# Performance work log

Hardware: AMD Instinct MI355X
Metric: run time of the kernel (lower is better)

## Reference

```python
"""Hybrid decoder layer: parallel head groups (Hymba-style) of multi-head latent attention
(DeepSeek-V3 style, low-rank compressed KV + decoupled rotary key) and a chunked causal
gMLP spatial-gating unit. Each branch is widened Mamba-style with a SiLU gate path.
Both branches read the same input, come from one combined input projection, are
concatenated over head groups and go through one output projection. Post-norm with
DeepNorm residual scaling: x <- LayerNorm(alpha * x + sublayer(x)).

Inputs:  x (BATCH, SEQ, D_MODEL) float32, positions (BATCH, SEQ) int32, weights.
Output:  (BATCH, SEQ, D_MODEL).
"""
import math
import jax, jax.numpy as jnp
from jax import lax
import numpy as np

D_MODEL = 1024
BATCH = 4
SEQ = 8192
DEPTH = 1

D_MIX = D_MODEL
MLA_HEADS = 8
MLA_NOPE = 64
MLA_ROPE = 32
MLA_V = 64
MLA_WIDTH = MLA_HEADS * MLA_V
Q_LORA = 256
KV_LORA = 128
ROPE_THETA = 10000.0
Q_BLOCK = 128
CHUNK = 128
G_HEADS = 8
G_WIDTH = D_MIX - MLA_WIDTH
G_HEAD_DIM = G_WIDTH // G_HEADS
D_IN = Q_LORA + KV_LORA + MLA_ROPE + MLA_WIDTH + 3 * G_WIDTH
DN_ALPHA = (2.0 * DEPTH) ** 0.25
DN_BETA = (8.0 * DEPTH) ** -0.25
EPS = 1e-5


def _rmsnorm(x, g):
    xf = x.astype(jnp.float32)
    y = xf * lax.rsqrt(jnp.mean(xf * xf, axis=-1, keepdims=True) + EPS)
    return (y * g.astype(jnp.float32)).astype(x.dtype)


def _layernorm(x, g, b):
    xf = x.astype(jnp.float32)
    mu = jnp.mean(xf, axis=-1, keepdims=True)
    var = jnp.mean(jnp.square(xf - mu), axis=-1, keepdims=True)
    y = (xf - mu) * lax.rsqrt(var + EPS)
    return (y * g.astype(jnp.float32) + b.astype(jnp.float32)).astype(x.dtype)


def _rope(t, positions):
    half = MLA_ROPE // 2
    inv_freq = 1.0 / (ROPE_THETA ** (jnp.arange(half, dtype=jnp.float32) / half))
    ang = positions.astype(jnp.float32)[..., None] * inv_freq
    cos = jnp.cos(ang)[:, :, None, :].astype(t.dtype)
    sin = jnp.sin(ang)[:, :, None, :].astype(t.dtype)
    t1, t2 = t[..., :half], t[..., half:]
    return jnp.concatenate([t1 * cos - t2 * sin, t1 * sin + t2 * cos], axis=-1)


def _causal_attention(q, k, v):
    b, s, h, dqk = q.shape
    dv = v.shape[-1]
    nb = s // Q_BLOCK
    scale = 1.0 / math.sqrt(dqk)
    qb = q.reshape(b, nb, Q_BLOCK, h, dqk).transpose(1, 0, 2, 3, 4)
    kpos = jnp.arange(s)

    def one_block(args):
        qi, i = args
        sc = jnp.einsum('bqhd,bkhd->bhqk', qi, k).astype(jnp.float32) * scale
        qpos = i * Q_BLOCK + jnp.arange(Q_BLOCK)
        mask = kpos[None, :] <= qpos[:, None]
        sc = jnp.where(mask[None, None], sc, -jnp.inf)
        p = jax.nn.softmax(sc, axis=-1).astype(v.dtype)
        return jnp.einsum('bhqk,bkhd->bqhd', p, v)

    o = lax.map(one_block, (qb, jnp.arange(nb)))
    return o.transpose(1, 0, 2, 3, 4).reshape(b, s, h, dv)


def setup_inputs(seed: int = 0) -> dict:
    key = jax.random.key(seed)
    ks = jax.random.split(key, 16)
    f32 = jnp.float32
    x = jax.random.normal(ks[0], (BATCH, SEQ, D_MODEL), f32)
    positions = jnp.broadcast_to(jnp.arange(SEQ, dtype=jnp.int32)[None, :], (BATCH, SEQ))
    w_in = jax.random.normal(ks[1], (D_MODEL, D_IN), f32) * D_MODEL ** -0.5
    q_norm_g = 1.0 + 0.02 * jax.random.normal(ks[2], (Q_LORA,), f32)
    w_uq = jax.random.normal(ks[3], (Q_LORA, MLA_HEADS * (MLA_NOPE + MLA_ROPE)), f32) * Q_LORA ** -0.5
    kv_norm_g = 1.0 + 0.02 * jax.random.normal(ks[4], (KV_LORA,), f32)
    w_ukv = jax.random.normal(ks[5], (KV_LORA, MLA_HEADS * (MLA_NOPE + MLA_V)), f32) * KV_LORA ** -0.5
    sgu_norm_g = 1.0 + 0.02 * jax.random.normal(ks[6], (G_WIDTH,), f32)
    sgu_norm_b = 0.02 * jax.random.normal(ks[7], (G_WIDTH,), f32)
    w_spatial = jax.random.normal(ks[8], (G_HEADS, CHUNK, CHUNK), f32) * CHUNK ** -0.5
    b_spatial = 1.0 + 0.02 * jax.random.normal(ks[9], (G_HEADS, CHUNK), f32)
    w_out = jax.random.normal(ks[10], (D_MIX, D_MODEL), f32) * (D_MIX ** -0.5) * DN_BETA
    ln_g = 1.0 + 0.02 * jax.random.normal(ks[11], (D_MODEL,), f32)
    ln_b = 0.02 * jax.random.normal(ks[12], (D_MODEL,), f32)
    return {"x": x, "positions": positions, "w_in": w_in, "q_norm_g": q_norm_g,
            "w_uq": w_uq, "kv_norm_g": kv_norm_g, "w_ukv": w_ukv,
            "sgu_norm_g": sgu_norm_g, "sgu_norm_b": sgu_norm_b,
            "w_spatial": w_spatial, "b_spatial": b_spatial, "w_out": w_out,
            "ln_g": ln_g, "ln_b": ln_b}


def _hybrid_mixer(h, positions, w_in, q_norm_g, w_uq, kv_norm_g, w_ukv,
                  sgu_norm_g, sgu_norm_b, w_spatial, b_spatial, w_out):
    b, s, _ = h.shape
    proj = jnp.einsum('bsd,de->bse', h, w_in)
    splits = np.cumsum([Q_LORA, KV_LORA, MLA_ROPE, MLA_WIDTH, G_WIDTH, G_WIDTH]).tolist()
    c_q, c_kv, k_rope, z_a, u, v = jnp.split(proj, splits, axis=-1)[:6]
    z_b = proj[..., splits[-1]:]

    q = jnp.einsum('bsr,re->bse', _rmsnorm(c_q, q_norm_g), w_uq)
    q = q.reshape(b, s, MLA_HEADS, MLA_NOPE + MLA_ROPE)
    q_nope, q_rope = q[..., :MLA_NOPE], _rope(q[..., MLA_NOPE:], positions)
    kv = jnp.einsum('bsr,re->bse', _rmsnorm(c_kv, kv_norm_g), w_ukv)
    kv = kv.reshape(b, s, MLA_HEADS, MLA_NOPE + MLA_V)
    k_nope, val = kv[..., :MLA_NOPE], kv[..., MLA_NOPE:]
    k_r = jnp.broadcast_to(_rope(k_rope[:, :, None, :], positions), (b, s, MLA_HEADS, MLA_ROPE))
    qf = jnp.concatenate([q_nope, q_rope], axis=-1)
    kf = jnp.concatenate([k_nope, k_r], axis=-1)
    attn = _causal_attention(qf, kf, val).reshape(b, s, MLA_WIDTH)
    out_a = attn * jax.nn.silu(z_a)

    u = jax.nn.gelu(u, approximate=False)
    v = _layernorm(jax.nn.gelu(v, approximate=False), sgu_norm_g, sgu_norm_b)
    nc = s // CHUNK
    vc = v.reshape(b, nc, CHUNK, G_HEADS, G_HEAD_DIM)
    causal = jnp.tril(jnp.ones((CHUNK, CHUNK), dtype=bool))
    w_s = jnp.where(causal[None], w_spatial, 0.0).astype(v.dtype)
    sv = jnp.einsum('hts,bcshd->bcthd', w_s, vc) + b_spatial.T[None, None, :, :, None]
    sgu = u * sv.reshape(b, s, G_WIDTH)
    out_b = sgu * jax.nn.silu(z_b)

    merged = jnp.concatenate([out_a, out_b], axis=-1)
    return jnp.einsum('bse,ed->bsd', merged, w_out)


def reference(x, positions, w_in, q_norm_g, w_uq, kv_norm_g, w_ukv,
              sgu_norm_g, sgu_norm_b, w_spatial, b_spatial, w_out, ln_g, ln_b):
    h = x
    for _ in range(DEPTH):
        y = _hybrid_mixer(h, positions, w_in, q_norm_g, w_uq, kv_norm_g, w_ukv,
                          sgu_norm_g, sgu_norm_b, w_spatial, b_spatial, w_out)
        h = _layernorm(DN_ALPHA * h + y, ln_g, ln_b)
    return h
```

## Files before the change

kernel.hip:

```cpp
#include <hip/hip_runtime.h>
#include <hip/hip_cooperative_groups.h>
#include <cstdio>
#include <cstdint>
namespace cg = cooperative_groups;
namespace pg8 {
#define PG8_LAS __attribute__((address_space(3)))
typedef unsigned short bf16_t;
typedef short bf16x8 __attribute__((ext_vector_type(8)));
typedef float f32x4 __attribute__((ext_vector_type(4)));
typedef unsigned u32x4 __attribute__((ext_vector_type(4)));
constexpr int BM = 256, BK = 64, HALF = 128, HTB = HALF * BK * 2  , STAGE_BYTES = 8 * HTB, NXCD = 8, WGM = 8;

__host__ __device__ __forceinline__ int lds_byte(int r, int c) { const int st = (r >> 4) * 2 + (c >> 5), rr = r & 15, cc = c & 31, ob = rr * 64 + cc * 2; return st * 1024 + (ob ^ (((ob >> 9) & 1) << 5)); }
__host__ __device__ __forceinline__ void stage_rc(int b, int& R, int& C) { const int st = b / 1024, sb = b % 1024, swz = sb ^ (((sb >> 9) & 1) << 5); R = (st >> 1) * 16 + swz / 64; C = (st & 1) * 32 + (swz % 64) / 2; }
__host__ __device__ __forceinline__ int perm32(int rho) { const int n = rho >> 4, i = rho & 15; return 8 * (i >> 2) + 4 * n + (i & 3); }

struct Unit { int pm, pn; };
struct Gemm { const bf16_t* A; const bf16_t* Bt; int M, N, K; };

struct StaticOrder {
    int nM, nN, nwg, G, c;
    __host__ __device__ void init(int M, int N, int G_, int c_) { nM = M / BM; nN = N / BM; nwg = nM * nN; G = G_; c = c_; }
    __host__ __device__ bool next(int i, Unit& u) const {
        const long L = (long)i * G + c; if (L >= nwg) return false;
// ... 110 lines not shown
            PG8_WAIT_V(8); PG8_WAIT_L(0); PG8_BAR; PG8_MMA(1, 0, At, B0); PG8_MMA(1, 1, At, B1); PG8_BAR; PG8_SCHED;
            PG8_LDB(B0, 1, 0); PG8_LDB(B1, 1, 1); PG8_SCHED; PG8_LDA(At, 1, 0); PG8_STAGE(PG8_SA(0, 1), a2 + hstep, voffA);
            PG8_WAIT_V(8); PG8_WAIT_L(0); PG8_BAR; PG8_MMA(0, 0, At, B0); PG8_MMA(0, 1, At, B1); PG8_BAR; PG8_SCHED;
            PG8_LDA(At, 1, 1); PG8_STAGE(PG8_SB(1, 0), b3, voffB); PG8_STAGE(PG8_SB(1, 1), b3 + hstep, voffB); PG8_STAGE(PG8_SA(1, 0), a3, voffA);
            PG8_WAIT_V(8); PG8_WAIT_L(0); PG8_BAR; PG8_MMA(1, 0, At, B0); PG8_MMA(1, 1, At, B1); PG8_BAR; PG8_SCHED;
            } else {
            PG8_LDB(B0, 0, 0); PG8_SCHED; PG8_LDA(At, 0, 0); PG8_STAGE(PG8_SA(1, 1), a1 + hstep, voffA);
            PG8_WAIT_L(8); PG8_BAR; PG8_WAIT_L(0); PG8_MMA(0, 0, At, B0); PG8_BAR; PG8_SCHED;
            PG8_LDB(B1, 0, 1); PG8_STAGE(PG8_SB(0, 0), b2, voffB);
            PG8_BAR; PG8_WAIT_L(0); PG8_MMA(0, 1, At, B1); PG8_BAR;
            PG8_LDA(At, 0, 1); PG8_STAGE(PG8_SA(0, 0), a2, voffA);
            PG8_BAR; PG8_WAIT_L(0); PG8_MMA(1, 0, At, B0); PG8_BAR; PG8_SCHED;
            PG8_STAGE(PG8_SB(0, 1), b2 + hstep, voffB);
            PG8_WAIT_V(6); PG8_BAR; PG8_MMA(1, 1, At, B1); PG8_BAR;
            PG8_LDB(B0, 1, 0); PG8_SCHED; PG8_LDA(At, 1, 0); PG8_STAGE(PG8_SA(0, 1), a2 + hstep, voffA);
            PG8_WAIT_L(8); PG8_BAR; PG8_WAIT_L(0); PG8_MMA(0, 0, At, B0); PG8_BAR; PG8_SCHED;
            PG8_LDB(B1, 1, 1); PG8_STAGE(PG8_SB(1, 0), b3, voffB);
            PG8_BAR; PG8_WAIT_L(0); PG8_MMA(0, 1, At, B1); PG8_BAR;
            PG8_LDA(At, 1, 1); PG8_STAGE(PG8_SA(1, 0), a3, voffA);
            PG8_BAR; PG8_WAIT_L(0); PG8_MMA(1, 0, At, B0); PG8_BAR; PG8_SCHED;
            PG8_STAGE(PG8_SB(1, 1), b3 + hstep, voffB);
            PG8_WAIT_V(6); PG8_BAR; PG8_MMA(1, 1, At, B1); PG8_BAR;
            }
        }
        if constexpr (ALIGN_EPI) { if (wr == 0) PG8_BAR; }
        if constexpr (!Epi::AFTER_DRAIN) { E(acc, cur, wr, wc, fr, fq); S.done(cur); }
        if (!has_next) break;
#pragma unroll
        for (int a = 0; a < 2; ++a)
#pragma unroll
            for (int b = 0; b < 2; ++b)
#pragma unroll
                for (int m = 0; m < 4; ++m)
#pragma unroll
                    for (int n = 0; n < 2; ++n) acc[a][b][m][n] = (f32x4){0.f, 0.f, 0.f, 0.f};
        cur = nxt; cA = nA; cB = nB; ++ui;
        if constexpr (ALIGN_EPI) { if (wr == 1) PG8_BAR; }
    }
    PG8_WAIT_V(0);
    if constexpr (!ALIGN_EPI) { if (wr == 0) PG8_BAR; }
    PG8_BAR;
    if constexpr (Epi::AFTER_DRAIN) { E.fused(acc, cur, wr, wc, fr, fq, lds, wid, lane); S.done(cur); }
#undef PG8_SA
#undef PG8_SB
#undef PG8_STAGE
#undef PG8_LDA
#undef PG8_LDB
#undef PG8_MMA
#undef PG8_WAIT_V
#undef PG8_WAIT_L
#undef PG8_BAR
#undef PG8_SCHED
}
}
#ifndef MK_SPLIT
#define MK_SPLIT 0
#endif
namespace mk {
#define LAS __attribute__((address_space(3)))
typedef unsigned short bf16_t;
typedef short bf16x8 __attribute__((ext_vector_type(8)));
typedef short s16x4 __attribute__((ext_vector_type(4)));
typedef float f32x4 __attribute__((ext_vector_type(4)));
typedef float f32x2 __attribute__((ext_vector_type(2)));
typedef float f32x16 __attribute__((ext_vector_type(16)));
typedef unsigned u32x4 __attribute__((ext_vector_type(4)));
typedef unsigned u32x2 __attribute__((ext_vector_type(2)));
using pg8::Unit;

constexpr int BATCH = 4, SEQ = 8192, DM = 1024, T = BATCH * SEQ, NH = 8;
constexpr int D_IN = 2464, N_IN = 2560;
constexpr float EPS = 1e-5f;
constexpr float DN_ALPHA = 1.189207115002721f;
constexpr float QSCALE = 0.10206207261596575f * 1.4426950408889634f;
constexpr int NWAVES = 8, NTHREADS = 512;

constexpr size_t MiB = 1u << 20;
constexpr size_t WS_WIN = 2 * MiB, WS_WUQ = 8 * MiB, WS_WUKV = 9 * MiB, WS_WOUT = 10 * MiB, WS_WSP = 12 * MiB;
constexpr size_t WS_SSQQ = 13 * MiB, WS_SSQKV = 13 * MiB + 512 * 1024, WS_VSTAT = 14 * MiB;
constexpr size_t WS_XB = 32 * MiB, WS_CQ = 96 * MiB, WS_CKV = 112 * MiB, WS_KR = 120 * MiB;
constexpr size_t WS_SZA = 128 * MiB, WS_GU = 160 * MiB, WS_GV = 192 * MiB, WS_SZB = 224 * MiB;
constexpr size_t WS_QN = 256 * MiB, WS_QR = 288 * MiB, WS_KN = 304 * MiB, WS_VV = 336 * MiB, WS_MG = 368 * MiB, WS_END = 432 * MiB;

constexpr int LDS_BYTES = 147456;

__device__ const float INVF[16] = {1.0f, 0.5623413324356079f, 0.3162277638912201f, 0.17782793939113617f, 0.10000000149011612f, 0.05623412877321243f,
    0.03162277862429619f, 0.017782794311642647f, 0.009999999776482582f, 0.005623413249850273f, 0.003162277862429619f, 0.0017782794311642647f,
    0.0010000000474974513f, 0.000562341301701963f, 0.0003162277862429619f, 0.00017782794020604342f};

__device__ __forceinline__ unsigned cvt2(float lo, float hi) { return pg8::cvt_pk_bf16(lo, hi); }
__device__ __forceinline__ u32x4 pack8(const f32x4 a, const f32x4 b) { u32x4 w; w.x = cvt2(a[0], a[1]); w.y = cvt2(a[2], a[3]); w.z = cvt2(b[0], b[1]); w.w = cvt2(b[2], b[3]); return w; }
__device__ __forceinline__ u32x2 pack4(const f32x4 a) { u32x2 w; w.x = cvt2(a[0], a[1]); w.y = cvt2(a[2], a[3]); return w; }
__device__ __forceinline__ float bf_lo(unsigned u) { return __uint_as_float(u << 16); }
__device__ __forceinline__ float bf_hi(unsigned u) { return __uint_as_float(u & 0xffff0000u); }
__device__ __forceinline__ f32x4 unpack4(const u32x2 w) { return (f32x4){bf_lo(w.x), bf_hi(w.x), bf_lo(w.y), bf_hi(w.y)}; }
__device__ __forceinline__ float silu_f(float x) { return x / (1.f + __expf(-x)); }
__device__ __forceinline__ f32x4 silu4(const f32x4 v) { return (f32x4){silu_f(v[0]), silu_f(v[1]), silu_f(v[2]), silu_f(v[3])}; }
__device__ __forceinline__ f32x4 gelu4(const f32x4 v) { const f32x2 a = pg8::gelu_pk((f32x2){v[0], v[1]}), b = pg8::gelu_pk((f32x2){v[2], v[3]}); return (f32x4){a.x, a.y, b.x, b.y}; }
__device__ __forceinline__ float sum4(const f32x4 v) { return (v[0] + v[1]) + (v[2] + v[3]); }
__device__ __forceinline__ float ssq4(const f32x4 v) { return (v[0] * v[0] + v[1] * v[1]) + (v[2] * v[2] + v[3] * v[3]); }
__device__ __forceinline__ float quad_sum(float s) { s += __shfl_xor(s, 16); s += __shfl_xor(s, 32); return s; }
__device__ __forceinline__ float wave_sum(float v) {
#pragma unroll
    for (int o = 1; o < 64; o <<= 1) v += __shfl_xor(v, o);
    return v;
}
__device__ __forceinline__ void rope4(const f32x4 t1, const f32x4 t2, int pos, int fq, f32x4& o1, f32x4& o2) {
    const float pf = (float)pos;
#pragma unroll
    for (int e = 0; e < 4; ++e) {
        const float ang = pf * INVF[4 * fq + e];
        const double x = (double)ang * 0.15915494309189535;
        const float fr = (float)(x - __builtin_rint(x));
        const float s = __builtin_amdgcn_sinf(fr), c = __builtin_amdgcn_cosf(fr);
        o1[e] = t1[e] * c - t2[e] * s; o2[e] = t1[e] * s + t2[e] * c;
    }
}

struct EpiInProj {
    static constexpr bool PERM = true, AFTER_DRAIN = false;
    bf16_t *CQ, *CKV, *KR, *ACT; float *SSQQ, *SSQKV, *VSTAT; const int* pos;
    __device__ __forceinline__ void operator()(const f32x4 (&acc)[2][2][4][2], const Unit& u, int wr, int wc, int fr, int fq) const {
        asm volatile("" : "+v"(fr), "+v"(fq));
        const int pn = u.pn, row0 = u.pm * 256 + wr * 64 + fr, cw = wc * 32 + 8 * fq;
        if (pn == 0) {
#pragma unroll
            for (int ai = 0; ai < 2; ++ai)
#pragma unroll
                for (int m = 0; m < 4; ++m) { const size_t row = row0 + ai * 128 + m * 16; float ss = 0.f;
#pragma unroll
                    for (int bj = 0; bj < 2; ++bj) { const f32x4 v0 = acc[ai][bj][m][0], v1 = acc[ai][bj][m][1]; ss += ssq4(v0) + ssq4(v1);
                        *(u32x4*)(CQ + row * 256 + bj * 128 + cw) = pack8(v0, v1); }
                    ss = quad_sum(ss); if (fq == 0) SSQQ[row * 4 + wc] = ss; }
        } else if (pn == 1) {
#pragma unroll
            for (int ai = 0; ai < 2; ++ai)
#pragma unroll
                for (int m = 0; m < 4; ++m) { const size_t row = row0 + ai * 128 + m * 16;
                    const f32x4 v0 = acc[ai][0][m][0], v1 = acc[ai][0][m][1]; float ss = ssq4(v0) + ssq4(v1);
                    *(u32x4*)(CKV + row * 128 + cw) = pack8(v0, v1);
                    ss = quad_sum(ss); if (fq == 0) SSQKV[row * 4 + wc] = ss;
                    if (wc == 0) { f32x4 o1, o2; rope4(acc[ai][1][m][0], acc[ai][1][m][1], pos[row], fq, o1, o2);
                        *(u32x2*)(KR + row * 32 + 4 * fq) = pack4(o1); *(u32x2*)(KR + row * 32 + 16 + 4 * fq) = pack4(o2); } }
        } else {
            const int seg = (pn - 2) >> 1, half = (pn - 2) & 1;
            bf16_t* dst = ACT + (size_t)seg * (16u << 20);
            const bool is_gelu = (seg == 1 || seg == 2);
#pragma unroll
            for (int ai = 0; ai < 2; ++ai)
#pragma unroll
                for (int m = 0; m < 4; ++m) { const size_t row = row0 + ai * 128 + m * 16; float s1 = 0.f, s2 = 0.f;
#pragma unroll
                    for (int bj = 0; bj < 2; ++bj) { f32x4 v0 = acc[ai][bj][m][0], v1 = acc[ai][bj][m][1];
                        if (is_gelu) { v0 = gelu4(v0); v1 = gelu4(v1); } else { v0 = silu4(v0); v1 = silu4(v1); }
                        s1 += sum4(v0) + sum4(v1); s2 += ssq4(v0) + ssq4(v1);
                        *(u32x4*)(dst + row * 512 + half * 256 + bj * 128 + cw) = pack8(v0, v1); }
                    if (seg == 2) { s1 = quad_sum(s1); s2 = quad_sum(s2); if (fq == 0) *(f32x2*)(VSTAT + (row * 8 + half * 4 + wc) * 2) = (f32x2){s1, s2}; } }
        }
    }
};
struct EpiQUp {
    static constexpr bool PERM = true, AFTER_DRAIN = false;
    bf16_t *QN, *QR; const float* SSQQ; const int* pos;
    __device__ __forceinline__ void operator()(const f32x4 (&acc)[2][2][4][2], const Unit& u, int wr, int wc, int fr, int fq) const {
        asm volatile("" : "+v"(fr), "+v"(fq));
        const int pn = u.pn, row0 = u.pm * 256 + wr * 64 + fr, cw = wc * 32 + 8 * fq;
// ... 132 lines not shown
            mx = fmaxf(mx, __shfl_xor(mx, 32));
            const float m_new = fmaxf(m_run, mx);
            const float alpha = __builtin_amdgcn_exp2f(m_run - m_new);
            float ls = 0.f;
#pragma unroll
            for (int r = 0; r < 16; ++r) { p0[r] = __builtin_amdgcn_exp2f(p0[r] - m_new); p1[r] = __builtin_amdgcn_exp2f(p1[r] - m_new); ls += p0[r] + p1[r]; }
            l_run = l_run * alpha + ls; m_run = m_new;
            if (__any(alpha != 1.f)) {
#pragma unroll
                for (int r = 0; r < 16; ++r) { o0[r] *= alpha; o1[r] *= alpha; }
            }
            bf16x8 pf[4];
            { u32x4 w;
              w.x = cvt2(p0[0], p0[1]); w.y = cvt2(p0[2], p0[3]); w.z = cvt2(p0[4], p0[5]); w.w = cvt2(p0[6], p0[7]); pf[0] = __builtin_bit_cast(bf16x8, w);
              w.x = cvt2(p0[8], p0[9]); w.y = cvt2(p0[10], p0[11]); w.z = cvt2(p0[12], p0[13]); w.w = cvt2(p0[14], p0[15]); pf[1] = __builtin_bit_cast(bf16x8, w);
              w.x = cvt2(p1[0], p1[1]); w.y = cvt2(p1[2], p1[3]); w.z = cvt2(p1[4], p1[5]); w.w = cvt2(p1[6], p1[7]); pf[2] = __builtin_bit_cast(bf16x8, w);
              w.x = cvt2(p1[8], p1[9]); w.y = cvt2(p1[10], p1[11]); w.z = cvt2(p1[12], p1[13]); w.w = cvt2(p1[14], p1[15]); pf[3] = __builtin_bit_cast(bf16x8, w); }
            const LAS unsigned char* vb = lds + cur * ATT_VSLOT + vfb;
#pragma unroll
            for (int ks = 0; ks < 4; ++ks) {
                const s16x4 a0 = vtr(vb + ks * 1024), a1 = vtr(vb + ks * 1024 + 512), b0 = vtr(vb + 4096 + ks * 1024), b1 = vtr(vb + 4096 + ks * 1024 + 512);
                const bf16x8 va = (bf16x8){a0[0], a0[1], a0[2], a0[3], a1[0], a1[1], a1[2], a1[3]}, vbq = (bf16x8){b0[0], b0[1], b0[2], b0[3], b1[0], b1[1], b1[2], b1[3]};
                o0 = __builtin_amdgcn_mfma_f32_32x32x16_bf16(va, pf[ks], o0, 0, 0, 0);
                o1 = __builtin_amdgcn_mfma_f32_32x32x16_bf16(vbq, pf[ks], o1, 0, 0, 0);
            }
        }
        if (t + 1 < NT) ATT_STORE(cur ^ 1);
        __syncthreads();
    }
#undef ATT_LOAD
#undef ATT_STORE
    const float inv = 1.f / (l_run + __shfl_xor(l_run, 32));
    const bf16_t* zrow = A.SZA + qrow * 512 + h * 64; bf16_t* orow = A.MG + qrow * 1024 + h * 64;
#pragma unroll
    for (int j = 0; j < 4; ++j) { const int d = 8 * j + 4 * hi;
        const f32x4 z0 = unpack4(*(const u32x2*)(zrow + d)), z1 = unpack4(*(const u32x2*)(zrow + 32 + d));
        const f32x4 a = (f32x4){o0[4 * j], o0[4 * j + 1], o0[4 * j + 2], o0[4 * j + 3]} * inv * z0, c = (f32x4){o1[4 * j], o1[4 * j + 1], o1[4 * j + 2], o1[4 * j + 3]} * inv * z1;
        *(u32x2*)(orow + d) = pack4(a); *(u32x2*)(orow + 32 + d) = pack4(c); }
}

struct SguT { const bf16_t *GV, *GU, *SZB, *WSP; const float *VSTAT, *g, *bta, *bsp; bf16_t* MG; };
__device__ __forceinline__ void sgu_unit(int chunk, int h, const SguT& S, LAS unsigned char* lds) {
    int tid_ = threadIdx.x; asm volatile("" : "+v"(tid_));
    const int tid = tid_, lane = tid & 63, r32 = lane & 31, hi = lane >> 5;
    const int wid = __builtin_amdgcn_readfirstlane(tid >> 6);
    const size_t row0 = (size_t)chunk * 128;
    {
        const int s = tid >> 2, ch = tid & 3; const size_t row = row0 + s;
        const f32x4* st = (const f32x4*)(S.VSTAT + row * 16);
        const f32x4 a = st[0], b = st[1], c = st[2], d = st[3];
        const float s1 = (a[0] + a[2]) + (b[0] + b[2]) + (c[0] + c[2]) + (d[0] + d[2]), s2 = (a[1] + a[3]) + (b[1] + b[3]) + (c[1] + c[3]) + (d[1] + d[3]);
        const float mean = s1 * (1.f / 512.f), var = fmaxf(s2 * (1.f / 512.f) - mean * mean, 0.f), rstd = 1.f / sqrtf(var + EPS);
#pragma unroll
        for (int dh = 0; dh < 2; ++dh) { const int c0 = h * 64 + dh * 32 + ch * 8;
            const u32x4 raw = *(const u32x4*)(S.GV + row * 512 + c0);
            const f32x4 g0 = *(const f32x4*)(S.g + c0), g1 = *(const f32x4*)(S.g + c0 + 4), b0 = *(const f32x4*)(S.bta + c0), b1 = *(const f32x4*)(S.bta + c0 + 4);
            f32x4 v0 = (f32x4){bf_lo(raw.x), bf_hi(raw.x), bf_lo(raw.y), bf_hi(raw.y)}, v1 = (f32x4){bf_lo(raw.z), bf_hi(raw.z), bf_lo(raw.w), bf_hi(raw.w)};
            v0 = (v0 - mean) * rstd * g0 + b0; v1 = (v1 - mean) * rstd * g1 + b1;
            *(LAS u32x4*)(lds + dh * 8192 + s * 64 + ch * 16) = pack8(v0, v1); }
    }
    __syncthreads();
    const int db = wid & 1, tb = wid >> 1, t = 32 * tb + r32, nks = 2 * tb + 2;
    f32x16 acc;
#pragma unroll
    for (int r = 0; r < 16; ++r) acc[r] = 0.f;
    const LAS unsigned char* vb = lds + db * 8192 + (8 * hi + ((lane & 15) >> 2)) * 64 + ((lane >> 4) & 1) * 32 + (lane & 3) * 8;
    const bf16_t* wrow = S.WSP + ((size_t)h * 128 + t) * 128 + 8 * hi;
    for (int ks = 0; ks < nks; ++ks) {
        const s16x4 a0 = vtr(vb + ks * 1024), a1 = vtr(vb + ks * 1024 + 256);
        const bf16x8 va = (bf16x8){a0[0], a0[1], a0[2], a0[3], a1[0], a1[1], a1[2], a1[3]};
        const bf16x8 wf = *(const bf16x8*)(wrow + 16 * ks);
        acc = __builtin_amdgcn_mfma_f32_32x32x16_bf16(va, wf, acc, 0, 0, 0);
    }
    const float bias = S.bsp[h * 128 + t];
    const size_t row = row0 + t; const int cbase = h * 64 + 32 * db;
#pragma unroll
    for (int j = 0; j < 4; ++j) { const int c = cbase + 8 * j + 4 * hi;
        const f32x4 gu = unpack4(*(const u32x2*)(S.GU + row * 512 + c)), zb = unpack4(*(const u32x2*)(S.SZB + row * 512 + c));
        const f32x4 sv = (f32x4){acc[4 * j], acc[4 * j + 1], acc[4 * j + 2], acc[4 * j + 3]} + bias;
        *(u32x2*)(S.MG + row * 1024 + 512 + c) = pack4(sv * gu * zb); }
    __syncthreads();
}

struct Args { const float* in[14]; float* out; unsigned char* ws; int ph_lo, ph_hi; };
static_assert(WS_GU - WS_SZA == 32 * MiB && WS_GV - WS_GU == 32 * MiB && WS_SZB - WS_GV == 32 * MiB && WS_VV - WS_KN == 32 * MiB, "epilogue pointer arithmetic");
static_assert(sizeof(Args) == 14 * 8 + 8 + 8 + 8, "Args has no padding");

__global__ void __launch_bounds__(NTHREADS, 2) mk_fwd(Args args) {
    extern __shared__ __attribute__((aligned(16))) unsigned char lds_raw[];
    LAS unsigned char* lds = (LAS unsigned char*)lds_raw;
    const int G = gridDim.x, bx = blockIdx.x, vcu = (G % 8 == 0) ? (bx % 8) * (G / 8) + bx / 8 : bx;
    const int lo = args.ph_lo, hi = args.ph_hi;
    const float* x = args.in[0]; const int* pos = (const int*)args.in[1];
#define WSPTR(name, type, off) unsigned char* name##_b = args.ws; asm volatile("" : "+s"(name##_b)); type* name = (type*)(name##_b + (off))
#ifndef MK_PHASES
#define MK_PHASES 63
#endif
#define IN(k) (((MK_PHASES >> (k)) & 1) && lo <= (k) && (k) < hi)
#define SEAM(k) do { if (IN(k) && IN((k) + 1)) { cg::this_grid().sync(); } } while (0)

    if (IN(0)) {
        const float *w_in = args.in[2], *q_g = args.in[3], *w_uq = args.in[4], *kv_g = args.in[5], *w_ukv = args.in[6], *w_sp = args.in[9], *w_out = args.in[11];
        WSPTR(WIN, bf16_t, WS_WIN); bf16_t *WUQ = WIN + (WS_WUQ - WS_WIN) / 2, *WUKV = WIN + (WS_WUKV - WS_WIN) / 2, *WOUT = WIN + (WS_WOUT - WS_WIN) / 2, *WSP = WIN + (WS_WSP - WS_WIN) / 2, *XB = WIN + (WS_XB - WS_WIN) / 2;
        int tid = threadIdx.x; asm volatile("" : "+v"(tid)); const int lane = tid & 63, wave = __builtin_amdgcn_readfirstlane(tid >> 6);
        LAS float* scr = (LAS float*)(lds + wave * 16384);
        const int gw = vcu * NWAVES + wave, NGW = G * NWAVES;
        constexpr int I_IN = (DM / 64) * (N_IN / 32), I_UQ = (256 / 64) * (768 / 32), I_UKV = (128 / 64) * (1024 / 32), I_OUT = (DM / 64) * (DM / 32);
        for (int it = gw; it < I_IN + I_UQ + I_UKV + I_OUT; it += NGW) {
            int r = it;
            if (r < I_IN) { transpose_item(w_in, DM, D_IN, N_IN, WIN, 0, nullptr, scr, r, lane); continue; } r -= I_IN;
            if (r < I_UQ) { transpose_item(w_uq, 256, 768, 768, WUQ, 1, q_g, scr, r, lane); continue; } r -= I_UQ;
            if (r < I_UKV) { transpose_item(w_ukv, 128, 1024, 1024, WUKV, 2, kv_g, scr, r, lane); continue; } r -= I_UKV;
            transpose_item(w_out, DM, DM, DM, WOUT, 3, nullptr, scr, r, lane);
        }
        const int gt = vcu * NTHREADS + tid, NGT = G * NTHREADS;
        for (int i = gt; i < NH * 128 * 128 / 8; i += NGT) {
            const int e = i * 8, tt = (e >> 7) & 127, s0 = e & 127;
            const f32x4 a = *(const f32x4*)(w_sp + e), b = *(const f32x4*)(w_sp + e + 4); f32x4 a2, b2;
#pragma unroll
            for (int j = 0; j < 4; ++j) { a2[j] = (s0 + j <= tt) ? a[j] : 0.f; b2[j] = (s0 + 4 + j <= tt) ? b[j] : 0.f; }
            *(u32x4*)(WSP + e) = pack8(a2, b2);
        }
        for (int i = gt; i < T * DM / 8; i += NGT) {
            const f32x4 a = *(const f32x4*)(x + (size_t)i * 8), b = *(const f32x4*)(x + (size_t)i * 8 + 4);
            *(u32x4*)(XB + (size_t)i * 8) = pack8(a, b);
        }
    }
    SEAM(0);
    if (IN(1)) {
        WSPTR(WIN, bf16_t, WS_WIN); bf16_t *XB = WIN + (WS_XB - WS_WIN) / 2, *CQ = WIN + (WS_CQ - WS_WIN) / 2, *CKV = WIN + (WS_CKV - WS_WIN) / 2, *KR = WIN + (WS_KR - WS_WIN) / 2, *SZA = WIN + (WS_SZA - WS_WIN) / 2;
        float *SSQQ = (float*)(WIN + (WS_SSQQ - WS_WIN) / 2), *SSQKV = (float*)(WIN + (WS_SSQKV - WS_WIN) / 2), *VSTAT = (float*)(WIN + (WS_VSTAT - WS_WIN) / 2);
        pg8::Gemm g{XB, WIN, T, N_IN, DM}; pg8::StaticOrder S; S.init(T, N_IN, G, bx);
        EpiInProj E{CQ, CKV, KR, SZA, SSQQ, SSQKV, VSTAT, pos};
        pg8::gemm_phase<EpiInProj, pg8::StaticOrder, true, true>(lds, g, S, E);
    }
    SEAM(1);
    if (IN(2)) {
        WSPTR(WIN, bf16_t, WS_WIN); bf16_t *WUQ = WIN + (WS_WUQ - WS_WIN) / 2, *WUKV = WIN + (WS_WUKV - WS_WIN) / 2, *CQ = WIN + (WS_CQ - WS_WIN) / 2, *CKV = WIN + (WS_CKV - WS_WIN) / 2, *QN = WIN + (WS_QN - WS_WIN) / 2, *QR = WIN + (WS_QR - WS_WIN) / 2, *KN = WIN + (WS_KN - WS_WIN) / 2;
        float *SSQQ = (float*)(WIN + (WS_SSQQ - WS_WIN) / 2), *SSQKV = (float*)(WIN + (WS_SSQKV - WS_WIN) / 2);
        { pg8::Gemm g{CQ, WUQ, T, 768, 256}; pg8::StaticOrder S; S.init(T, 768, G, bx);
          EpiQUp E{QN, QR, SSQQ, pos};
          pg8::gemm_phase<EpiQUp, pg8::StaticOrder, true, true>(lds, g, S, E); }
        { pg8::Gemm g{CKV, WUKV, T, 1024, 128}; pg8::StaticOrder S; S.init(T, 1024, G, bx);
          EpiKVUp E{KN, SSQKV};
          pg8::gemm_phase<EpiKVUp, pg8::StaticOrder, true, true>(lds, g, S, E); }
    }
    SEAM(2);
    if (IN(3)) {
        const float *sgu_g = args.in[7], *sgu_b = args.in[8], *b_sp = args.in[10];
        WSPTR(WIN, bf16_t, WS_WIN); bf16_t *WSP = WIN + (WS_WSP - WS_WIN) / 2, *KR = WIN + (WS_KR - WS_WIN) / 2, *SZA = WIN + (WS_SZA - WS_WIN) / 2, *GU = WIN + (WS_GU - WS_WIN) / 2, *GV = WIN + (WS_GV - WS_WIN) / 2, *SZB = WIN + (WS_SZB - WS_WIN) / 2,
            *QN = WIN + (WS_QN - WS_WIN) / 2, *QR = WIN + (WS_QR - WS_WIN) / 2, *KN = WIN + (WS_KN - WS_WIN) / 2, *VV = WIN + (WS_VV - WS_WIN) / 2, *MG = WIN + (WS_MG - WS_WIN) / 2;
        float* VSTAT = (float*)(WIN + (WS_VSTAT - WS_WIN) / 2);
        const AttT A{QN, QR, KN, KR, VV, SZA, MG};
        for (int idx = vcu; idx < BATCH * NH * 32; idx += G) {
            const int i = idx >> 8, v = idx & 255, bh = v >> 3, s = v & 7;
            const int qb = (i == 0) ? s : (i == 1) ? 15 - s : (i == 2) ? 16 + s : 31 - s;
            attn_unit(bh >> 3, bh & 7, qb, A, lds);
        }
        const SguT Sg{GV, GU, SZB, WSP, VSTAT, sgu_g, sgu_b, b_sp, MG};
        for (int idx = vcu; idx < (T / 128) * NH; idx += G) sgu_unit(idx >> 3, idx & 7, Sg, lds);
    }
    SEAM(3);
    if (IN(4)) {
        WSPTR(WIN, bf16_t, WS_WIN); bf16_t *WOUT = WIN + (WS_WOUT - WS_WIN) / 2, *MG = WIN + (WS_MG - WS_WIN) / 2;
        pg8::Gemm g{MG, WOUT, T, DM, DM}; pg8::StaticOrder S; S.init(T, DM, G, bx);
        EpiOut E{x, args.out};
        pg8::gemm_phase<EpiOut, pg8::StaticOrder, true, true>(lds, g, S, E);
    }
    SEAM(4);
    if (IN(5)) {
        const float *ln_g = args.in[12], *ln_b = args.in[13];
        int tid = threadIdx.x; asm volatile("" : "+v"(tid)); const int lane = tid & 63, wave = __builtin_amdgcn_readfirstlane(tid >> 6);
        const int gw = vcu * NWAVES + wave, NGW = G * NWAVES;
        f32x4 gg[4], bb[4];
#pragma unroll
        for (int j = 0; j < 4; ++j) { gg[j] = *(const f32x4*)(ln_g + 4 * lane + 256 * j); bb[j] = *(const f32x4*)(ln_b + 4 * lane + 256 * j); }
        for (int m = gw; m < T; m += NGW) {
            f32x4* rowp = (f32x4*)(args.out + (size_t)m * DM) + lane;
            f32x4 v[4]; float s = 0.f;
#pragma unroll
            for (int j = 0; j < 4; ++j) { v[j] = rowp[64 * j]; s += sum4(v[j]); }
            const float mean = wave_sum(s) * (1.f / DM); float s2 = 0.f;
#pragma unroll
            for (int j = 0; j < 4; ++j) { v[j] = v[j] - mean; s2 += ssq4(v[j]); }
            const float rstd = 1.f / sqrtf(wave_sum(s2) * (1.f / DM) + EPS);
#pragma unroll
            for (int j = 0; j < 4; ++j) rowp[64 * j] = v[j] * rstd * gg[j] + bb[j];
        }
    }
#undef IN
#undef SEAM
}
}

extern "C" void kernel_launch(void* const* d_in, const int* in_sizes, int n_in, void* d_out, int out_size, void* d_ws, size_t ws_size, hipStream_t stream) {
    using namespace mk;
    static int grid = 0;
    if (grid == 0) {
        if (n_in != 14 || in_sizes[0] != T * DM || out_size != T * DM || ws_size < WS_END) {
            fprintf(stderr, "kernel_launch: unexpected problem (n_in %d, in0 %d, out %d, ws %zu)\n", n_in, n_in > 0 ? in_sizes[0] : -1, out_size, ws_size); grid = -1; return; }
        int dev = 0, cus = 0, per_cu = 0;
        if (hipGetDevice(&dev) != hipSuccess || hipDeviceGetAttribute(&cus, hipDeviceAttributeMultiprocessorCount, dev) != hipSuccess) { grid = -1; return; }
        if (hipFuncSetAttribute((const void*)mk_fwd, hipFuncAttributeMaxDynamicSharedMemorySize, LDS_BYTES) != hipSuccess) { fprintf(stderr, "kernel_launch: hipFuncSetAttribute failed\n"); grid = -1; return; }
        if (hipOccupancyMaxActiveBlocksPerMultiprocessor(&per_cu, (const void*)mk_fwd, NTHREADS, LDS_BYTES) != hipSuccess || per_cu < 1) {
            fprintf(stderr, "kernel_launch: occupancy query reports %d workgroups per CU\n", per_cu); (void)hipGetLastError(); grid = -1; return; }
        grid = cus;
    }
    if (grid < 0) return;
    Args a{};
    for (int i = 0; i < 14; ++i) a.in[i] = (const float*)d_in[i];
    a.out = (float*)d_out; a.ws = (unsigned char*)d_ws;
#if MK_SPLIT
    for (int p = 0; p < 6; ++p) { a.ph_lo = p; a.ph_hi = p + 1; hipLaunchKernelGGL(mk_fwd, dim3(grid), dim3(NTHREADS), LDS_BYTES, stream, a); }
#else
    a.ph_lo = 0; a.ph_hi = 6;
    void* kargs[] = {&a};
    const hipError_t e = hipLaunchCooperativeKernel((const void*)mk_fwd, dim3(grid), dim3(NTHREADS), kargs, LDS_BYTES, stream);
    if (e != hipSuccess) fprintf(stderr, "kernel_launch: cooperative launch failed: %s (grid %d)\n", hipGetErrorString(e), grid);
#endif
}
```

Measured before the change: 1.144 ms.

## Replace cooperative grid sync with hierarchical per-XCD atomic barrier

Result: faster. 1.039 ms (-9.3%).

```diff
diff --git a/kernel.hip b/kernel.hip
--- a/kernel.hip
+++ b/kernel.hip
@@ -216,6 +216,8 @@
 constexpr size_t WS_SZA = 128 * MiB, WS_GU = 160 * MiB, WS_GV = 192 * MiB, WS_SZB = 224 * MiB;
 constexpr size_t WS_QN = 256 * MiB, WS_QR = 288 * MiB, WS_KN = 304 * MiB, WS_VV = 336 * MiB, WS_MG = 368 * MiB, WS_END = 432 * MiB;
 
+constexpr size_t WS_BAR = 0, BAR_BYTES = 16384;
+constexpr int LDS_MISC = 131072 + 320;
 constexpr int LDS_BYTES = 147456;
 
 __device__ const float INVF[16] = {1.0f, 0.5623413324356079f, 0.3162277638912201f, 0.17782793939113617f, 0.10000000149011612f, 0.05623412877321243f,
@@ -514,6 +516,74 @@
     __syncthreads();
 }
 
+#define XB_TMO      128
+#define XB_XCNT(j)  (256  + 64 * (j))
+#define XB_XSUB(j)  (1280 + 64 * (j))
+#define XB_XGEN(j)  (2304 + 64 * (j))
+#define XB_TOP      3328
+#define XB_TOPGEN   3392
+#define XCD_BAR_WORDS 3456
+#define XB_SPIN_CAP (1u << 18)
+
+__device__ __forceinline__ unsigned xb_ld(unsigned* p)              { return __hip_atomic_load(p, __ATOMIC_RELAXED, __HIP_MEMORY_SCOPE_AGENT); }
+__device__ __forceinline__ unsigned xb_add(unsigned* p, unsigned v) { return __hip_atomic_fetch_add(p, v, __ATOMIC_RELAXED, __HIP_MEMORY_SCOPE_AGENT); }
+__device__ __forceinline__ unsigned xb_xcc_id() { return (unsigned)__builtin_amdgcn_s_getreg((3 << 11) | 20) & 0xFu; }
+#define XB_SPIN(cond, bar) do { unsigned _sp = 0; while (cond) { __builtin_amdgcn_s_sleep(1); \
+    if ((++_sp & 255u) == 0u) { if (xb_ld(&(bar)[XB_TMO])) break; if (_sp > XB_SPIN_CAP) { atomicAdd(&(bar)[XB_TMO], 1u); break; } } } } while (0)
+
+struct XcdBarrier {
+    unsigned* bar; unsigned x;
+    volatile LAS unsigned* st;
+};
+
+__device__ __forceinline__ XcdBarrier xcd_barrier_post(unsigned* bar, volatile LAS unsigned* st) {
+    XcdBarrier b; b.bar = bar; b.x = xb_xcc_id(); b.st = st;
+    if (threadIdx.x == 0) (void)xb_add(&bar[XB_XCNT(b.x)], 1u);
+    return b;
+}
+__device__ __forceinline__ void xcd_barrier_complete(unsigned* bar, unsigned x, unsigned& nloc, unsigned& nx) {
+    const unsigned G = gridDim.x * gridDim.y * gridDim.z;
+    unsigned sum, cnt, mine, sp = 0u;
+    for (;;) {
+        sum = 0u; cnt = 0u; mine = 0u;
+#pragma unroll
+        for (unsigned j = 0; j < 16; ++j) { const unsigned c = xb_ld(&bar[XB_XCNT(j)]); sum += c; cnt += (c > 0u) ? 1u : 0u; mine = (j == x) ? c : mine; }
+        if (sum == G) break;
+        __builtin_amdgcn_s_sleep(1);
+        if ((++sp & 255u) == 0u) { if (xb_ld(&bar[XB_TMO])) break; if (sp > XB_SPIN_CAP) { atomicAdd(&bar[XB_TMO], 1u); break; } }
+    }
+    nloc = mine > 0u ? mine : 1u; nx = cnt > 0u ? cnt : 1u;
+}
+
+__device__ __forceinline__ void xcd_barrier(const XcdBarrier& b) {
+    asm volatile("s_waitcnt vmcnt(0)" ::: "memory");
+    __syncthreads();
+    if (threadIdx.x == 0) {
+        unsigned* bar = b.bar;
+        __builtin_amdgcn_s_waitcnt(0);
+        unsigned nloc = b.st[0], nx = b.st[1];
+        if (nloc == 0u) { xcd_barrier_complete(bar, b.x, nloc, nx); b.st[0] = nloc; b.st[1] = nx; }
+        const unsigned old = xb_add(&bar[XB_XSUB(b.x)], 1u);
+        const unsigned gen = old / nloc;
+        if (old + 1u == (gen + 1u) * nloc) {
+            __builtin_amdgcn_fence(__ATOMIC_RELEASE, "agent");
+            asm volatile("s_waitcnt vmcnt(0)" ::: "memory");
+            const unsigned og = xb_add(&bar[XB_TOP], 1u);
+            const unsigned tg = og / nx;
+            if (og + 1u == (tg + 1u) * nx) xb_add(&bar[XB_TOPGEN], 1u);
+            else XB_SPIN(xb_ld(&bar[XB_TOPGEN]) == tg, bar);
+            __builtin_amdgcn_fence(__ATOMIC_ACQUIRE, "agent");
+            xb_add(&bar[XB_XGEN(b.x)], 1u);
+            asm volatile("s_waitcnt vmcnt(0)" ::: "memory");
+        } else {
+            XB_SPIN(xb_ld(&bar[XB_XGEN(b.x)]) == gen, bar);
+            __builtin_amdgcn_fence(__ATOMIC_ACQUIRE, "agent");
+            asm volatile("s_waitcnt vmcnt(0)" ::: "memory");
+        }
+    }
+    __syncthreads();
+}
+
 struct Args { const float* in[14]; float* out; unsigned char* ws; int ph_lo, ph_hi; };
 static_assert(WS_GU - WS_SZA == 32 * MiB && WS_GV - WS_GU == 32 * MiB && WS_SZB - WS_GV == 32 * MiB && WS_VV - WS_KN == 32 * MiB, "epilogue pointer arithmetic");
 static_assert(sizeof(Args) == 14 * 8 + 8 + 8 + 8, "Args has no padding");
@@ -521,17 +591,25 @@
 __global__ void __launch_bounds__(NTHREADS, 2) mk_fwd(Args args) {
     extern __shared__ __attribute__((aligned(16))) unsigned char lds_raw[];
     LAS unsigned char* lds = (LAS unsigned char*)lds_raw;
+    if (threadIdx.x < 32) ((LAS unsigned*)(lds + 131072))[threadIdx.x + 64] = 0u;
+    __syncthreads();
+    XcdBarrier bar = xcd_barrier_post((unsigned*)(args.ws + WS_BAR), (volatile LAS unsigned*)(lds + LDS_MISC));
+    if (args.ph_lo < 0) cg::this_grid().sync();
     const int G = gridDim.x, bx = blockIdx.x, vcu = (G % 8 == 0) ? (bx % 8) * (G / 8) + bx / 8 : bx;
     const int lo = args.ph_lo, hi = args.ph_hi;
     const float* x = args.in[0]; const int* pos = (const int*)args.in[1];
 #define WSPTR(name, type, off) unsigned char* name##_b = args.ws; asm volatile("" : "+s"(name##_b)); type* name = (type*)(name##_b + (off))
+#ifndef MK_REP
+#define MK_REP 0
+#endif
+#define REP(k) for (int rep_ = 0; rep_ < 1 + ((MK_REP >> (k)) & 1); ++rep_)
 #ifndef MK_PHASES
 #define MK_PHASES 63
 #endif
 #define IN(k) (((MK_PHASES >> (k)) & 1) && lo <= (k) && (k) < hi)
-#define SEAM(k) do { if (IN(k) && IN((k) + 1)) { cg::this_grid().sync(); } } while (0)
-
-    if (IN(0)) {
+#define SEAM(k) do { if (IN(k) && IN((k) + 1)) { xcd_barrier(bar); } } while (0)
+
+    if (IN(0)) REP(0) {
         const float *w_in = args.in[2], *q_g = args.in[3], *w_uq = args.in[4], *kv_g = args.in[5], *w_ukv = args.in[6], *w_sp = args.in[9], *w_out = args.in[11];
         WSPTR(WIN, bf16_t, WS_WIN); bf16_t *WUQ = WIN + (WS_WUQ - WS_WIN) / 2, *WUKV = WIN + (WS_WUKV - WS_WIN) / 2, *WOUT = WIN + (WS_WOUT - WS_WIN) / 2, *WSP = WIN + (WS_WSP - WS_WIN) / 2, *XB = WIN + (WS_XB - WS_WIN) / 2;
         int tid = threadIdx.x; asm volatile("" : "+v"(tid)); const int lane = tid & 63, wave = __builtin_amdgcn_readfirstlane(tid >> 6);
@@ -559,7 +637,7 @@
         }
     }
     SEAM(0);
-    if (IN(1)) {
+    if (IN(1)) REP(1) {
         WSPTR(WIN, bf16_t, WS_WIN); bf16_t *XB = WIN + (WS_XB - WS_WIN) / 2, *CQ = WIN + (WS_CQ - WS_WIN) / 2, *CKV = WIN + (WS_CKV - WS_WIN) / 2, *KR = WIN + (WS_KR - WS_WIN) / 2, *SZA = WIN + (WS_SZA - WS_WIN) / 2;
         float *SSQQ = (float*)(WIN + (WS_SSQQ - WS_WIN) / 2), *SSQKV = (float*)(WIN + (WS_SSQKV - WS_WIN) / 2), *VSTAT = (float*)(WIN + (WS_VSTAT - WS_WIN) / 2);
         pg8::Gemm g{XB, WIN, T, N_IN, DM}; pg8::StaticOrder S; S.init(T, N_IN, G, bx);
@@ -567,7 +645,7 @@
         pg8::gemm_phase<EpiInProj, pg8::StaticOrder, true, true>(lds, g, S, E);
     }
     SEAM(1);
-    if (IN(2)) {
+    if (IN(2)) REP(2) {
         WSPTR(WIN, bf16_t, WS_WIN); bf16_t *WUQ = WIN + (WS_WUQ - WS_WIN) / 2, *WUKV = WIN + (WS_WUKV - WS_WIN) / 2, *CQ = WIN + (WS_CQ - WS_WIN) / 2, *CKV = WIN + (WS_CKV - WS_WIN) / 2, *QN = WIN + (WS_QN - WS_WIN) / 2, *QR = WIN + (WS_QR - WS_WIN) / 2, *KN = WIN + (WS_KN - WS_WIN) / 2;
         float *SSQQ = (float*)(WIN + (WS_SSQQ - WS_WIN) / 2), *SSQKV = (float*)(WIN + (WS_SSQKV - WS_WIN) / 2);
         { pg8::Gemm g{CQ, WUQ, T, 768, 256}; pg8::StaticOrder S; S.init(T, 768, G, bx);
@@ -584,23 +662,23 @@
             *QN = WIN + (WS_QN - WS_WIN) / 2, *QR = WIN + (WS_QR - WS_WIN) / 2, *KN = WIN + (WS_KN - WS_WIN) / 2, *VV = WIN + (WS_VV - WS_WIN) / 2, *MG = WIN + (WS_MG - WS_WIN) / 2;
         float* VSTAT = (float*)(WIN + (WS_VSTAT - WS_WIN) / 2);
         const AttT A{QN, QR, KN, KR, VV, SZA, MG};
-        for (int idx = vcu; idx < BATCH * NH * 32; idx += G) {
+        REP(3) for (int idx = vcu; idx < BATCH * NH * 32; idx += G) {
             const int i = idx >> 8, v = idx & 255, bh = v >> 3, s = v & 7;
             const int qb = (i == 0) ? s : (i == 1) ? 15 - s : (i == 2) ? 16 + s : 31 - s;
             attn_unit(bh >> 3, bh & 7, qb, A, lds);
         }
         const SguT Sg{GV, GU, SZB, WSP, VSTAT, sgu_g, sgu_b, b_sp, MG};
-        for (int idx = vcu; idx < (T / 128) * NH; idx += G) sgu_unit(idx >> 3, idx & 7, Sg, lds);
+        REP(6) for (int idx = vcu; idx < (T / 128) * NH; idx += G) sgu_unit(idx >> 3, idx & 7, Sg, lds);
     }
     SEAM(3);
-    if (IN(4)) {
+    if (IN(4)) REP(4) {
         WSPTR(WIN, bf16_t, WS_WIN); bf16_t *WOUT = WIN + (WS_WOUT - WS_WIN) / 2, *MG = WIN + (WS_MG - WS_WIN) / 2;
         pg8::Gemm g{MG, WOUT, T, DM, DM}; pg8::StaticOrder S; S.init(T, DM, G, bx);
         EpiOut E{x, args.out};
         pg8::gemm_phase<EpiOut, pg8::StaticOrder, true, true>(lds, g, S, E);
     }
     SEAM(4);
-    if (IN(5)) {
+    if (IN(5)) REP(5) {
         const float *ln_g = args.in[12], *ln_b = args.in[13];
         int tid = threadIdx.x; asm volatile("" : "+v"(tid)); const int lane = tid & 63, wave = __builtin_amdgcn_readfirstlane(tid >> 6);
         const int gw = vcu * NWAVES + wave, NGW = G * NWAVES;
@@ -639,6 +717,7 @@
         grid = cus;
     }
     if (grid < 0) return;
+    if (hipMemsetAsync((char*)d_ws + WS_BAR, 0, BAR_BYTES, stream) != hipSuccess) { fprintf(stderr, "kernel_launch: memset failed\n"); return; }
     Args a{};
     for (int i = 0; i < 14; ++i) a.in[i] = (const float*)d_in[i];
     a.out = (float*)d_out; a.ws = (unsigned char*)d_ws;
```
